# Kernel tuning notes

Hardware: AMD Instinct MI355X
Metric: run time of the kernel (lower is better)

## Reference

```python
import math
import jax, jax.numpy as jnp
from jax import lax
import numpy as np

D_MODEL = 1024
BATCH = 2
SEQ = 8192
DEPTH = 2

HEAD_DIM = 64
MIX_WIDTH = D_MODEL
N_MIXERS = 4
HEADS_PER_MIXER = MIX_WIDTH // (N_MIXERS * HEAD_DIM)
GROUP_WIDTH = HEADS_PER_MIXER * HEAD_DIM
N_HEADS_TOTAL = N_MIXERS * HEADS_PER_MIXER
QUERY_BLOCK = 128
NUM_BUCKETS = 32
REL_MAX_DIST = 2048
DILATED_CONFIGS = ((128, 1), (512, 4), (2048, 16))
SWA_WINDOW = 128
SWA_KV_HEADS = HEADS_PER_MIXER // 2
DIFF_QK_DIM = HEAD_DIM // 2
CMP_LEN = 32
CMP_STRIDE = 16
CMP_HIDDEN = 256
SLC_BLOCK = 64
SLC_TOPK = 16
NSA_WINDOW = 512
NSA_BRANCHES = 3
RMS_EPS = 1e-6
NEG_INF = -1e30
FORCE_SELECT = 1e9
TINY = 1e-30
PROJ_SIZES = (
    GROUP_WIDTH, GROUP_WIDTH, GROUP_WIDTH,
    GROUP_WIDTH, SWA_KV_HEADS * HEAD_DIM, SWA_KV_HEADS * HEAD_DIM,
    GROUP_WIDTH, GROUP_WIDTH, GROUP_WIDTH,
    GROUP_WIDTH, HEAD_DIM, HEAD_DIM, HEAD_DIM, HEAD_DIM, HEAD_DIM, HEAD_DIM,
    HEADS_PER_MIXER * NSA_BRANCHES,
    MIX_WIDTH,
)
PROJ_WIDTH = sum(PROJ_SIZES)


def rms_norm(t, g):
    tf = t.astype(jnp.float32)
    y = tf * lax.rsqrt(jnp.mean(tf * tf, axis=-1, keepdims=True) + RMS_EPS) * g.astype(jnp.float32)
    return y.astype(t.dtype)


def t5_bucket(dist):
    n = jnp.maximum(dist, 0)
    max_exact = NUM_BUCKETS // 2
    nf = jnp.maximum(n, 1).astype(jnp.float32)
    large = max_exact + (jnp.log(nf / max_exact) / math.log(REL_MAX_DIST / max_exact)
                         * (NUM_BUCKETS - max_exact)).astype(jnp.int32)
    large = jnp.minimum(large, NUM_BUCKETS - 1)
    return jnp.where(n < max_exact, n, large)


def rel_bias(dist, table_h):
    return jnp.take(table_h, t5_bucket(dist), axis=0).astype(jnp.float32)


def masked_probs(s, valid, sink=None):
    s = jnp.where(valid, s, NEG_INF)
    m = jnp.max(s, axis=-1, keepdims=True)
    if sink is not None:
        m = jnp.maximum(m, sink)
    p = jnp.exp(s - m) * valid
    den = jnp.sum(p, axis=-1, keepdims=True)
    if sink is not None:
        den = den + jnp.exp(sink - m)
    return p, m, den


def banded_attention(q, k, v, table_h, max_dist, dist_scale=1, sink=None):
    bt, nh, seq_len, dh = q.shape
    n_prev = -(-max_dist // QUERY_BLOCK)
    nb = -(-seq_len // QUERY_BLOCK)
    pad = nb * QUERY_BLOCK - seq_len
    pad_seq = lambda t: jnp.pad(t, ((0, 0), (0, 0), (0, pad), (0, 0))).reshape(bt, nh, nb, QUERY_BLOCK, dh)
    qb = pad_seq(q)
    front = ((0, 0), (0, 0), (n_prev, 0), (0, 0), (0, 0))
    kbp = jnp.pad(pad_seq(k), front)
    vbp = jnp.pad(pad_seq(v), front)
    kk = jnp.concatenate([kbp[:, :, i:i + nb] for i in range(n_prev + 1)], axis=3)
    vv = jnp.concatenate([vbp[:, :, i:i + nb] for i in range(n_prev + 1)], axis=3)
    s = jnp.einsum('bhnqd,bhnkd->bhnqk', qb, kk).astype(jnp.float32) * (dh ** -0.5)
    qi = jnp.arange(QUERY_BLOCK)
    kj = jnp.arange((n_prev + 1) * QUERY_BLOCK) - n_prev * QUERY_BLOCK
    dist = qi[:, None] - kj[None, :]
    kpos = jnp.arange(nb)[:, None] * QUERY_BLOCK + kj[None, :]
    valid = ((dist >= 0) & (dist <= max_dist))[None] & (kpos >= 0)[:, None, :]
    s = s + rel_bias(dist * dist_scale, table_h).transpose(2, 0, 1)[:, None]
    if sink is not None:
        sink = sink.astype(jnp.float32).reshape(-1, 1, 1, 1)
    p, m, den = masked_probs(s, valid, sink)
    o = jnp.einsum('bhnqk,bhnkd->bhnqd', p, vv.astype(jnp.float32)) / den
    lse = (m + jnp.log(den))[..., 0]
    o = o.reshape(bt, nh, nb * QUERY_BLOCK, dh)[:, :, :seq_len]
    lse = lse.reshape(bt, nh, nb * QUERY_BLOCK)[:, :, :seq_len]
    return o.astype(q.dtype), lse


def dilated_attention(q, k, v, table_h):
    b, nh, s, dh = q.shape
    outs, lses = [], []
    for window, rate in DILATED_CONFIGS:
        fold = lambda t: t.reshape(b, nh, s // rate, rate, dh).transpose(0, 3, 1, 2, 4).reshape(b * rate, nh, s // rate, dh)
        o, lse = banded_attention(fold(q), fold(k), fold(v), table_h, window // rate, dist_scale=rate)
        outs.append(o.reshape(b, rate, nh, s // rate, dh).transpose(0, 2, 3, 1, 4).reshape(b, nh, s, dh).astype(jnp.float32))
        lses.append(lse.reshape(b, rate, nh, s // rate).transpose(0, 2, 3, 1).reshape(b, nh, s))
    wts = jax.nn.softmax(jnp.stack(lses, axis=0), axis=0)
    return jnp.sum(wts[..., None] * jnp.stack(outs, axis=0), axis=0).astype(q.dtype)


def diff_attention(q, k, v, lam, table_h):
    b, nh, s, _, dq = q.shape
    dv = v.shape[-1]
    kpos = jnp.arange(s)
    vf = v.astype(jnp.float32)
    lam = lam.astype(jnp.float32)

    def block(n):
        qb = lax.dynamic_slice_in_dim(q, n * QUERY_BLOCK, QUERY_BLOCK, axis=2)
        sc = jnp.einsum('bhqcd,bhkcd->bhcqk', qb, k).astype(jnp.float32) * (dq ** -0.5)
        qpos = n * QUERY_BLOCK + jnp.arange(QUERY_BLOCK)
        dist = qpos[:, None] - kpos[None, :]
        sc = sc + rel_bias(dist, table_h).transpose(2, 0, 1)[:, None]
        p, _, den = masked_probs(sc, dist >= 0)
        p = p / den
        a = p[:, :, 0] - lam * p[:, :, 1]
        return jnp.einsum('bhqk,bhkd->bhqd', a, vf)

    o = lax.map(block, jnp.arange(s // QUERY_BLOCK))
    return o.transpose(1, 2, 0, 3, 4).reshape(b, nh, s, dv)


def compress(t, pos, w1, b1, w2, b2):
    b, s, dh = t.shape
    chunks = t.reshape(b, s // CMP_STRIDE, CMP_STRIDE, dh)
    blocks = jnp.concatenate([chunks[:, :-1], chunks[:, 1:]], axis=2) + pos
    blocks = blocks.reshape(b, blocks.shape[1], CMP_LEN * dh)
    return jax.nn.gelu(blocks @ w1 + b1) @ w2 + b2


def nsa_attention(q, k_c, v_c, k_s, v_s, k_w, v_w, gates, cmp_pos, cmp_w1, cmp_b1, cmp_w2, cmp_b2, k_gains, table_h):
    b, nh, s, dh = q.shape
    scale = dh ** -0.5
    kc = rms_norm(compress(k_c, cmp_pos[0], cmp_w1[0], cmp_b1[0], cmp_w2[0], cmp_b2[0]), k_gains[0])
    vc = compress(v_c, cmp_pos[1], cmp_w1[1], cmp_b1[1], cmp_w2[1], cmp_b2[1]).astype(jnp.float32)
    n_cmp = kc.shape[1]
    cmp_end = jnp.arange(n_cmp) * CMP_STRIDE + CMP_LEN - 1
    n_blk = s // SLC_BLOCK
    n_sel = min(SLC_TOPK, n_blk)
    blk_ids = jnp.arange(n_blk)
    overlap = ((cmp_end[:, None] - CMP_LEN + 1 < (blk_ids[None, :] + 1) * SLC_BLOCK)
               & (cmp_end[:, None] >= blk_ids[None, :] * SLC_BLOCK)).astype(jnp.float32)
    ks_blocks = rms_norm(k_s, k_gains[1]).reshape(b, n_blk, SLC_BLOCK, dh)
    vs_blocks = v_s.reshape(b, n_blk, SLC_BLOCK, dh)
    b_idx = jnp.arange(b)[:, None, None]

    def chunk(n):
        qb = lax.dynamic_slice_in_dim(q, n * QUERY_BLOCK, QUERY_BLOCK, axis=2)
        qpos = n * QUERY_BLOCK + jnp.arange(QUERY_BLOCK)
        cdist = qpos[:, None] - cmp_end[None, :]
        sc = jnp.einsum('bhqd,bcd->bhqc', qb, kc).astype(jnp.float32) * scale
        sc = sc + rel_bias(cdist, table_h).transpose(2, 0, 1)
        p, _, den = masked_probs(sc, cdist >= 0)
        p = p / jnp.maximum(den, TINY)
        o_cmp = jnp.einsum('bhqc,bcd->bhqd', p, vc)
        imp = jnp.einsum('bhqc,cj->bqj', p, overlap)
        cur = qpos // SLC_BLOCK
        forced = (blk_ids == 0) | (blk_ids == cur[:, None]) | (blk_ids == cur[:, None] - 1)
        imp = jnp.where(forced, FORCE_SELECT, jnp.where(blk_ids <= cur[:, None], imp, NEG_INF))
        _, idx = lax.top_k(imp, n_sel)
        ks = ks_blocks[b_idx, idx].reshape(b, QUERY_BLOCK, n_sel * SLC_BLOCK, dh)
        vs = vs_blocks[b_idx, idx].reshape(b, QUERY_BLOCK, n_sel * SLC_BLOCK, dh)
        kpos = (idx[..., None] * SLC_BLOCK + jnp.arange(SLC_BLOCK)).reshape(b, QUERY_BLOCK, n_sel * SLC_BLOCK)
        sdist = qpos[None, :, None] - kpos
        ss = jnp.einsum('bhqd,bqkd->bhqk', qb, ks).astype(jnp.float32) * scale
        ss = ss + jnp.moveaxis(rel_bias(sdist, table_h), -1, 1)
        p2, _, den2 = masked_probs(ss, (sdist >= 0)[:, None])
        o_slc = jnp.einsum('bhqk,bqkd->bhqd', p2, vs.astype(jnp.float32)) / den2
        return o_cmp, o_slc

    o_cmp, o_slc = lax.map(chunk, jnp.arange(s // QUERY_BLOCK))
    unblock = lambda o: o.transpose(1, 2, 0, 3, 4).reshape(b, nh, s, dh)
    kw = jnp.repeat(rms_norm(k_w, k_gains[2])[:, None], nh, axis=1)
    vw = jnp.repeat(v_w[:, None], nh, axis=1)
    o_win, _ = banded_attention(q, kw, vw, table_h, NSA_WINDOW - 1)
    g = jax.nn.sigmoid(gates.astype(jnp.float32))
    o = g[..., 0:1] * unblock(o_cmp) + g[..., 1:2] * unblock(o_slc) + g[..., 2:3] * o_win.astype(jnp.float32)
    return o.astype(q.dtype)


def setup_inputs(seed: int = 0) -> dict:
    key = jax.random.key(seed)
    ks = jax.random.split(key, 15)
    nrm = lambda k, shape, sc: sc * jax.random.normal(k, shape, jnp.float32)
    return {
        'x': nrm(ks[0], (BATCH, SEQ, D_MODEL), 1.0),
        'rel_bias_table': nrm(ks[1], (NUM_BUCKETS, N_HEADS_TOTAL), 0.5),
        'norm_w': 1.0 + nrm(ks[2], (DEPTH, D_MODEL), 0.02),
        'w_in': nrm(ks[3], (DEPTH, D_MODEL, PROJ_WIDTH), D_MODEL ** -0.5),
        'w_out': nrm(ks[4], (DEPTH, MIX_WIDTH, D_MODEL), MIX_WIDTH ** -0.5),
        'qk_gain': 1.0 + nrm(ks[5], (DEPTH, 8, HEAD_DIM), 0.02),
        'qk_gain_diff': 1.0 + nrm(ks[6], (DEPTH, 2, DIFF_QK_DIM), 0.02),
        'attn_sinks': nrm(ks[7], (DEPTH, HEADS_PER_MIXER), 1.0),
        'diff_lambda': nrm(ks[8], (DEPTH, 4, DIFF_QK_DIM), 0.1),
        'diff_subln': 1.0 + nrm(ks[9], (DEPTH, HEAD_DIM), 0.02),
        'cmp_pos': nrm(ks[10], (DEPTH, 2, CMP_LEN, HEAD_DIM), 0.02),
        'cmp_w1': nrm(ks[11], (DEPTH, 2, CMP_LEN * HEAD_DIM, CMP_HIDDEN), (CMP_LEN * HEAD_DIM) ** -0.5),
        'cmp_b1': nrm(ks[12], (DEPTH, 2, CMP_HIDDEN), 0.02),
        'cmp_w2': nrm(ks[13], (DEPTH, 2, CMP_HIDDEN, HEAD_DIM), CMP_HIDDEN ** -0.5),
        'cmp_b2': nrm(ks[14], (DEPTH, 2, HEAD_DIM), 0.02),
    }


def reference(x, rel_bias_table, norm_w, w_in, w_out, qk_gain, qk_gain_diff, attn_sinks, diff_lambda,
              diff_subln, cmp_pos, cmp_w1, cmp_b1, cmp_w2, cmp_b2):
    b, s, _ = x.shape
    split_points = np.cumsum(PROJ_SIZES)[:-1]
    tables = [rel_bias_table[:, m * HEADS_PER_MIXER:(m + 1) * HEADS_PER_MIXER] for m in range(N_MIXERS)]
# ... rest of the reference not shown
```

## Files before the change

kernel.hip:

```cpp
#include <hip/hip_runtime.h>
#include <stdint.h>
#include <math.h>

typedef unsigned short bf16_t;
__device__ __forceinline__ float bf2f(bf16_t v) { return __uint_as_float((unsigned)v << 16); }
__device__ __forceinline__ bf16_t f2bf(float f) { unsigned u = __float_as_uint(f); return (bf16_t)((u + 0x7fffu + ((u >> 16) & 1u)) >> 16); }

constexpr int NB = 2, S = 8192, DM = 1024, MROWS = NB * S, PW = 3724, HP = 3840;
constexpr int C_AQ = 0, C_AK = 256, C_AV = 512, C_BQ = 768, C_BK = 1024, C_BV = 1152, C_CQ = 1280, C_CK = 1536, C_CV = 1792,
              C_DQ = 2048, C_KC = 2304, C_VC = 2368, C_KS = 2432, C_VS = 2496, C_KW = 2560, C_VW = 2624, C_GT = 2688, C_SILU = 2816;
constexpr float EPS = 1e-6f;
__device__ __forceinline__ int opq(int v) { asm volatile("" : "+v"(v)); return v; }

__device__ __forceinline__ int t5_bucket(int n) {
    if (n < 16) return n < 0 ? 0 : n;
    int b = 16;
    b += (n >= 22); b += (n >= 30); b += (n >= 40); b += (n >= 54); b += (n >= 73); b += (n >= 99); b += (n >= 134); b += (n >= 182);
    b += (n >= 246); b += (n >= 332); b += (n >= 450); b += (n >= 609); b += (n >= 825); b += (n >= 1117); b += (n >= 1513);
    return b;
}

__device__ __forceinline__ void k_rmsnorm(const int wave, const int lane, const float* __restrict__ x, const float* __restrict__ g, bf16_t* __restrict__ xn) {
    if (wave >= MROWS) return;
    const float4* xr = (const float4*)(x + (size_t)wave * DM);
    float4 v[4]; float ss = 0.f;
#pragma unroll
    for (int j = 0; j < 4; ++j) { v[j] = xr[lane + 64 * j]; ss += (v[j].x * v[j].x + v[j].y * v[j].y) + (v[j].z * v[j].z + v[j].w * v[j].w); }
#pragma unroll
    for (int o = 1; o < 64; o <<= 1) ss += __shfl_xor(ss, o);
    const float rstd = rsqrtf(ss * (1.f / DM) + EPS);
#pragma unroll
    for (int j = 0; j < 4; ++j) {
        const float4 gg = ((const float4*)g)[lane + 64 * j];
        uint2 o; o.x = (unsigned)f2bf(v[j].x * rstd * gg.x) | ((unsigned)f2bf(v[j].y * rstd * gg.y) << 16);
        o.y = (unsigned)f2bf(v[j].z * rstd * gg.z) | ((unsigned)f2bf(v[j].w * rstd * gg.w) << 16);
        ((uint2*)(xn + (size_t)wave * DM))[lane + 64 * j] = o;
    }
}

template <int D>
__device__ __forceinline__ float dot_row(const float* q, const bf16_t* kr) {
    float s = 0.f;
#pragma unroll
    for (int c = 0; c < D / 8; ++c) {
        const uint4 r = *(const uint4*)(kr + 8 * c);
        s += q[8 * c + 0] * __uint_as_float(r.x << 16) + q[8 * c + 1] * __uint_as_float(r.x & 0xffff0000u);
        s += q[8 * c + 2] * __uint_as_float(r.y << 16) + q[8 * c + 3] * __uint_as_float(r.y & 0xffff0000u);
        s += q[8 * c + 4] * __uint_as_float(r.z << 16) + q[8 * c + 5] * __uint_as_float(r.z & 0xffff0000u);
        s += q[8 * c + 6] * __uint_as_float(r.w << 16) + q[8 * c + 7] * __uint_as_float(r.w & 0xffff0000u);
        if (c & 1) asm volatile("" ::: "memory");
    }
    return s;
}
__device__ __forceinline__ void os_step(float s, const bf16_t* vr, float& m, float& den, float* o) {
    const float mn = fmaxf(m, s), sc = __expf(m - mn), p = __expf(s - mn);
    den = den * sc + p; m = mn;
#pragma unroll
    for (int c = 0; c < 8; ++c) {
        const uint4 r = *(const uint4*)(vr + 8 * c);
        o[8 * c + 0] = o[8 * c + 0] * sc + p * __uint_as_float(r.x << 16); o[8 * c + 1] = o[8 * c + 1] * sc + p * __uint_as_float(r.x & 0xffff0000u);
        o[8 * c + 2] = o[8 * c + 2] * sc + p * __uint_as_float(r.y << 16); o[8 * c + 3] = o[8 * c + 3] * sc + p * __uint_as_float(r.y & 0xffff0000u);
        o[8 * c + 4] = o[8 * c + 4] * sc + p * __uint_as_float(r.z << 16); o[8 * c + 5] = o[8 * c + 5] * sc + p * __uint_as_float(r.z & 0xffff0000u);
        o[8 * c + 6] = o[8 * c + 6] * sc + p * __uint_as_float(r.w << 16); o[8 * c + 7] = o[8 * c + 7] * sc + p * __uint_as_float(r.w & 0xffff0000u);
        if (c & 1) asm volatile("" ::: "memory");
    }
}
template <int D>
__device__ __forceinline__ void load_q(float* q, const bf16_t* p) {
#pragma unroll
    for (int c = 0; c < D / 8; ++c) {
        const uint4 r = *(const uint4*)(p + 8 * c);
        q[8 * c + 0] = __uint_as_float(r.x << 16); q[8 * c + 1] = __uint_as_float(r.x & 0xffff0000u);
        q[8 * c + 2] = __uint_as_float(r.y << 16); q[8 * c + 3] = __uint_as_float(r.y & 0xffff0000u);
        q[8 * c + 4] = __uint_as_float(r.z << 16); q[8 * c + 5] = __uint_as_float(r.z & 0xffff0000u);
        q[8 * c + 6] = __uint_as_float(r.w << 16); q[8 * c + 7] = __uint_as_float(r.w & 0xffff0000u);
    }
}

#define LAS __attribute__((address_space(3)))
namespace pg8 {
#define PG8_LAS __attribute__((address_space(3)))
typedef unsigned short bf16_t;
typedef short bf16x8 __attribute__((ext_vector_type(8)));
typedef float f32x4 __attribute__((ext_vector_type(4)));
typedef unsigned u32x4 __attribute__((ext_vector_type(4)));
constexpr int BM = 256, BK = 64, HALF = 128, HTB = HALF * BK * 2  , STAGE_BYTES = 8 * HTB, NXCD = 8, WGM = 8;

__host__ __device__ __forceinline__ int lds_byte(int r, int c) { const int st = (r >> 4) * 2 + (c >> 5), rr = r & 15, cc = c & 31, ob = rr * 64 + cc * 2; return st * 1024 + (ob ^ (((ob >> 9) & 1) << 5)); }
// ... 172 lines not shown
        const int col0 = pn * BM + 64 * wc + 8 * fq;
#pragma unroll
        for (int ai = 0; ai < 2; ++ai)
#pragma unroll
            for (int m = 0; m < 4; ++m) {
                const int row = u.pm * BM + ai * HALF + wr * 64 + m * 16 + fr;
                f32x4 v[2][2];
                const float rsc = rowss ? rsqrtf((float)((const unsigned long long*)rowss)[row] * (1.f / (1048576.f * 1024.f)) + 1e-6f) : 1.f;
#pragma unroll
                for (int bj = 0; bj < 2; ++bj)
#pragma unroll
                    for (int n = 0; n < 2; ++n) v[bj][n] = acc[ai][bj][m][n] * rsc;
                if (mode == 1 || mode == 2) {
                    float s0 = 0.f, s1 = 0.f;
#pragma unroll
                    for (int n = 0; n < 2; ++n) {
                        s0 += v[0][n][0] * v[0][n][0] + v[0][n][1] * v[0][n][1] + v[0][n][2] * v[0][n][2] + v[0][n][3] * v[0][n][3];
                        s1 += v[1][n][0] * v[1][n][0] + v[1][n][1] * v[1][n][1] + v[1][n][2] * v[1][n][2] + v[1][n][3] * v[1][n][3];
                    }
                    s0 += __shfl_xor(s0, 16); s0 += __shfl_xor(s0, 32);
                    s1 += __shfl_xor(s1, 16); s1 += __shfl_xor(s1, 32);
                    float r0, r1;
                    if (mode == 1) { r0 = r1 = rsqrtf((s0 + s1) * (1.f / 64.f) + 1e-6f) * qs; }
                    else { r0 = rsqrtf(s0 * (1.f / 32.f) + 1e-6f) * qs; r1 = rsqrtf(s1 * (1.f / 32.f) + 1e-6f) * qs; }
#pragma unroll
                    for (int n = 0; n < 2; ++n) { v[0][n] = v[0][n] * r0 * gv[0][n]; v[1][n] = v[1][n] * r1 * gv[1][n]; }
                } else if (mode == 3) {
#pragma unroll
                    for (int bj = 0; bj < 2; ++bj)
#pragma unroll
                        for (int n = 0; n < 2; ++n)
#pragma unroll
                            for (int e = 0; e < 4; ++e) { const float x = v[bj][n][e]; v[bj][n][e] = x * __builtin_amdgcn_rcpf(1.f + __expf(-x)); }
                } else if (mode == 4) {
#pragma unroll
                    for (int bj = 0; bj < 2; ++bj)
#pragma unroll
                        for (int n = 0; n < 2; ++n)
#pragma unroll
                            for (int e = 0; e < 4; ++e) { const float x = v[bj][n][e]; v[bj][n][e] = __builtin_amdgcn_rcpf(1.f + __expf(-x)); }
                }
                bf16_t* rowp = H + (size_t)row * 3840 + col0;
#pragma unroll
                for (int bj = 0; bj < 2; ++bj) {
                    u32x4 w; w.x = cvt_pk_bf16(v[bj][0][0], v[bj][0][1]); w.y = cvt_pk_bf16(v[bj][0][2], v[bj][0][3]);
                    w.z = cvt_pk_bf16(v[bj][1][0], v[bj][1][1]); w.w = cvt_pk_bf16(v[bj][1][2], v[bj][1][3]);
                    *(u32x4*)(rowp + 32 * bj) = w;
                }
            }
    }
};
struct EpiOut {
    static constexpr bool PERM = false, AFTER_DRAIN = false;
    const float* xprev; float* out;
    PG8_LAS float* exch;
    bf16_t* xn; const float* gnext; float* rowss;
    __device__ __forceinline__ void operator()(const f32x4 (&acc)[2][2][4][2], const Unit& u, int wr, int wc, int fr, int fq) const {
        const int col0 = u.pn * BM + wc * 32 + 4 * fq;
        f32x4 gn[2][2];
#pragma unroll
        for (int bj = 0; bj < 2; ++bj)
#pragma unroll
            for (int n = 0; n < 2; ++n) gn[bj][n] = xn ? *(const f32x4*)(gnext + col0 + bj * HALF + n * 16) : (f32x4){0.f, 0.f, 0.f, 0.f};
#pragma unroll
        for (int ai = 0; ai < 2; ++ai)
#pragma unroll
            for (int m = 0; m < 4; ++m) {
                const int row = u.pm * BM + ai * HALF + wr * 64 + m * 16 + fr;
                const size_t off = (size_t)row * 1024 + col0;
                float ss = 0.f;
#pragma unroll
                for (int bj = 0; bj < 2; ++bj)
#pragma unroll
                    for (int n = 0; n < 2; ++n) {
                        const f32x4 b = *(const f32x4*)(xprev + off + bj * HALF + n * 16);
                        const f32x4 v = b + acc[ai][bj][m][n];
                        *(f32x4*)(out + off + bj * HALF + n * 16) = v;
                        if (xn) {
                            ss += (v[0] * v[0] + v[1] * v[1]) + (v[2] * v[2] + v[3] * v[3]);
                            const f32x4 w = v * gn[bj][n];
                            uint2 o; o.x = cvt_pk_bf16(w[0], w[1]); o.y = cvt_pk_bf16(w[2], w[3]);
                            *(uint2*)(xn + off + bj * HALF + n * 16) = o;
                        }
                    }
                if (xn) {
                    ss += __shfl_xor(ss, 16); ss += __shfl_xor(ss, 32);
                    if (fq == 0) exch[(ai * HALF + wr * 64 + m * 16 + fr) * 4 + wc] = ss;
                }
            }
        if (xn) {
            asm volatile("s_waitcnt lgkmcnt(0)" ::: "memory"); __builtin_amdgcn_s_barrier(); asm volatile("" ::: "memory");
            if (wc == 0) {
                const int lane = fq * 16 + fr;
#pragma unroll
                for (int k = 0; k < 2; ++k) {
                    const int rl = k * HALF + wr * 64 + lane;
                    const f32x4 p = *(const PG8_LAS f32x4*)(exch + rl * 4);
                    const float tot = (p[0] + p[1]) + (p[2] + p[3]);
                    atomicAdd((unsigned long long*)rowss + (u.pm * BM + rl), (unsigned long long)(tot * 1048576.f + 0.5f));
                }
            }
        }
    }
};
}

template <int MODE>
__device__ __forceinline__ void p0_transpose_item(const float* __restrict__ W, bf16_t* __restrict__ WT, LAS float* scr, int item, int lane, int KR = 1024, int NC = 1024) {
    const int NSRC = MODE == 0 ? 3724 : NC, NG = MODE == 0 ? 120 : NC / 32;
    const int kb = item / NG, nb = item % NG, k0 = 64 * kb, hc0 = 32 * nb;
    const int hc = hc0 + (lane & 31);
    int src = hc;
    if (MODE == 0) src = hc < 2700 ? hc : (hc < 2816 ? -1 : hc - 116);
#pragma unroll 8
    for (int i = 0; i < 32; ++i) { const int kk = 2 * i + (lane >> 5); scr[kk * 33 + (lane & 31)] = src >= 0 ? W[(size_t)(k0 + kk) * NSRC + src] : 0.f; }
    asm volatile("s_waitcnt lgkmcnt(0)" ::: "memory");
    const int c = lane & 7;
#pragma unroll
    for (int j = 0; j < 4; ++j) {
        const int n = (lane >> 3) + 8 * j; const LAS float* s = scr + (8 * c) * 33 + n;
        const int hcn = hc0 + n;
        int drow = hcn;
        if (MODE == 0) drow = (hcn & ~255) + ((hcn >> 5) & 1) * 128 + ((hcn >> 6) & 3) * 32 + (hcn & 31);
        uint4 o; o.x = (unsigned)f2bf(s[0]) | ((unsigned)f2bf(s[33]) << 16); o.y = (unsigned)f2bf(s[66]) | ((unsigned)f2bf(s[99]) << 16);
        o.z = (unsigned)f2bf(s[132]) | ((unsigned)f2bf(s[165]) << 16); o.w = (unsigned)f2bf(s[198]) | ((unsigned)f2bf(s[231]) << 16);
        if (MODE == 2) { const int k = k0 + 8 * c; *(uint4*)(WT + ((size_t)((((drow >> 5) * 8 + (k >> 8)) * 16 + ((k >> 4) & 15)) * 64 + ((k >> 3) & 1) * 32 + (drow & 31))) * 8) = o; }
        else *(uint4*)(WT + (size_t)drow * KR + k0 + 8 * c) = o;
    }
    asm volatile("s_waitcnt lgkmcnt(0)" ::: "memory");
}

namespace att {
typedef short bf16x8 __attribute__((ext_vector_type(8)));
typedef short v4i16 __attribute__((ext_vector_type(4)));
typedef float f32x16 __attribute__((ext_vector_type(16)));
typedef float f32x2_t __attribute__((ext_vector_type(2)));
typedef __bf16 bf16x2_t __attribute__((ext_vector_type(2)));
typedef unsigned u32x4 __attribute__((ext_vector_type(4)));
typedef float f32x4 __attribute__((ext_vector_type(4)));
__device__ __forceinline__ unsigned cvtpk(float lo, float hi) { f32x2_t v = {lo, hi}; bf16x2_t b = __builtin_convertvector(v, bf16x2_t); return __builtin_bit_cast(unsigned, b); }
__device__ __forceinline__ int crow(int r, int h) { return (r & 3) + 8 * (r >> 2) + 4 * h; }
constexpr float LOG2E = 1.4426950408889634f;
constexpr int L_KV = 0, KVB = 16384  , L_TAB = 32768  , L_WSCR = 83968  , L_IMP = 92160  , L_Q = 124928, L_SEL = 125184  , L_SB = 126464  ;

struct StageRegs { u32x4 k, v; };
__device__ __forceinline__ void stage_load(StageRegs& sr, const bf16_t* kp, const bf16_t* vp, bool valid, int ch) {
    sr.k = (u32x4){0u, 0u, 0u, 0u}; sr.v = sr.k;
    if (valid) { sr.k = *(const u32x4*)(kp + ch * 8); sr.v = *(const u32x4*)(vp + ch * 8); }
}
__device__ __forceinline__ void stage_write(LAS unsigned char* buf, const StageRegs& sr, int row, int ch) {
    *(LAS u32x4*)(buf + row * 128 + ((ch ^ (row & 7)) << 4)) = sr.k;
    *(LAS u32x4*)(buf + 8192 + (ch >> 2) * 4096 + row * 64 + (ch & 3) * 16) = sr.v;
}
__device__ __forceinline__ f32x16 load_tab16(const LAS float* tbl, int TSP, int jb) {
    const int sh = jb & 3; const LAS float* tp = tbl + sh * TSP + (jb - sh);
    const f32x4 t0 = *(const LAS f32x4*)(tp), t1 = *(const LAS f32x4*)(tp + 8), t2 = *(const LAS f32x4*)(tp + 16), t3 = *(const LAS f32x4*)(tp + 24);
    return (f32x16){t0[0], t0[1], t0[2], t0[3], t1[0], t1[1], t1[2], t1[3], t2[0], t2[1], t2[2], t2[3], t3[0], t3[1], t3[2], t3[3]};
}
__device__ __forceinline__ float exp_sum16(f32x16& acc) {
    float sa = 0.f, sb = 0.f;
#pragma unroll
    for (int r = 0; r < 16; r += 2) {
        acc[r] = __builtin_amdgcn_exp2f(acc[r]); acc[r + 1] = __builtin_amdgcn_exp2f(acc[r + 1]);
        sa += acc[r]; asm volatile("" : "+v"(sa)); sb += acc[r + 1]; asm volatile("" : "+v"(sb));
    }
    return sa + sb;
}
__device__ __forceinline__ f32x16 splat16(float v) { return (f32x16){v, v, v, v, v, v, v, v, v, v, v, v, v, v, v, v}; }
// ... 687 lines not shown
        sum = 0u; cnt = 0u; mine = 0u;
#pragma unroll
        for (unsigned j = 0; j < 16; ++j) { const unsigned c = xb_ld(&bar[XB_XCNT(j)]); sum += c; cnt += (c > 0u) ? 1u : 0u; mine = (j == x) ? c : mine; }
        if (sum == G) break;
        __builtin_amdgcn_s_sleep(1);
        if ((++sp & 255u) == 0u) { if (xb_ld(&bar[XB_TMO])) break; if (sp > XB_SPIN_CAP) { atomicAdd(&bar[XB_TMO], 1u); break; } }
    }
    nloc = mine > 0u ? mine : 1u; nx = cnt > 0u ? cnt : 1u;
}
__device__ __forceinline__ void xcd_barrier(const XcdBarrier& b) {
    asm volatile("s_waitcnt vmcnt(0)" ::: "memory");
    __syncthreads();
    if (threadIdx.x == 0) {
        unsigned* bar = b.bar;
        __builtin_amdgcn_s_waitcnt(0);
        unsigned nloc = b.st[0], nx = b.st[1];
        if (nloc == 0u) { xcd_barrier_complete(bar, b.x, nloc, nx); b.st[0] = nloc; b.st[1] = nx; }
        const unsigned old = xb_add(&bar[XB_XSUB(b.x)], 1u);
        const unsigned gen = old / nloc;
        if (old + 1u == (gen + 1u) * nloc) {
            __builtin_amdgcn_fence(__ATOMIC_RELEASE, "agent");
            asm volatile("s_waitcnt vmcnt(0)" ::: "memory");
            const unsigned og = xb_add(&bar[XB_TOP], 1u);
            const unsigned tg = og / nx;
            if (og + 1u == (tg + 1u) * nx) xb_add(&bar[XB_TOPGEN], 1u);
            else XB_SPIN(xb_ld(&bar[XB_TOPGEN]) == tg, bar);
            __builtin_amdgcn_fence(__ATOMIC_ACQUIRE, "agent");
            xb_add(&bar[XB_XGEN(b.x)], 1u);
            asm volatile("s_waitcnt vmcnt(0)" ::: "memory");
        } else {
            XB_SPIN(xb_ld(&bar[XB_XGEN(b.x)]) == gen, bar);
            __builtin_amdgcn_fence(__ATOMIC_ACQUIRE, "agent");
            asm volatile("s_waitcnt vmcnt(0)" ::: "memory");
        }
    }
    __syncthreads();
}

constexpr int NT = 512, LDS_BYTES = 147456, MISC_OFF = 131072 + 320;
#ifndef R_C
#define R_C 1
#endif
#ifndef R_D
#define R_D 1
#endif
#ifndef R_AB
#define R_AB 1
#endif
#ifndef R_G1
#define R_G1 1
#endif
constexpr size_t MiB = 1u << 20;
constexpr size_t WS_CTL = 0, CTL_ZERO_BYTES = 65536;
constexpr size_t WS_NSCR = 184 * MiB;
constexpr size_t WS_H = 2 * MiB, WS_XN = 124 * MiB, WS_T0 = 158 * MiB, WS_IMP = 208 * MiB, WS_SEL = 217 * MiB, WS_HID = 218 * MiB, WS_KC = 221 * MiB, WS_VC = 222 * MiB, WS_WIN = 224 * MiB, WS_WOUT = 240 * MiB, WS_MX = 1 * MiB, WS_DA = 245 * MiB, WS_CW1 = 246 * MiB, WS_CW2 = 250 * MiB, WS_RSS = 251 * MiB;

struct Args { const float* in[15]; float* out; unsigned char* ws; };

__global__ void __launch_bounds__(NT, 2) mega_fwd(Args args) {
    extern __shared__ __attribute__((aligned(16))) unsigned char lds[];
    const int tid = threadIdx.x, lane = tid & 63, wid = tid >> 6;
    const int G = gridDim.x, bid = blockIdx.x;
    volatile LAS unsigned* MISC = (volatile LAS unsigned*)((LAS unsigned char*)lds + MISC_OFF);
    if (tid < 32) MISC[tid] = 0u;
    __syncthreads();
    unsigned char* ws = args.ws;
    XcdBarrier bar = xcd_barrier_post((unsigned*)(ws + WS_CTL) + 4096, MISC + 8);
    const float* x = args.in[0]; const float* tab = args.in[1]; const float* norm_w = args.in[2];
    const float* w_in = args.in[3]; const float* w_out = args.in[4]; const float* qk_gain = args.in[5];
    const float* qk_gain_diff = args.in[6]; const float* sinks = args.in[7]; const float* diff_lambda = args.in[8];
    const float* diff_subln = args.in[9]; const float* cmp_pos = args.in[10]; const float* cmp_w1 = args.in[11];
    const float* cmp_b1 = args.in[12]; const float* cmp_w2 = args.in[13]; const float* cmp_b2 = args.in[14];
    float* out = args.out;
    bf16_t* H = (bf16_t*)(ws + WS_H);
    bf16_t* XN = (bf16_t*)(ws + WS_XN); bf16_t* Y = XN;
    float* T0 = (float*)(ws + WS_T0);
    float* OC = T0; float* OS_ = T0 + (size_t)MROWS * 256; float* OW = T0 + (size_t)MROWS * 512; float* CT = T0;
    float* IMP = (float*)(ws + WS_IMP); unsigned* SEL = (unsigned*)(ws + WS_SEL); float* HID = (float*)(ws + WS_HID);
    float* KC = (float*)(ws + WS_KC); float* VC = (float*)(ws + WS_VC);
    const int GT = G * NT, GW = G * 8;
    bf16_t* WinT = (bf16_t*)(ws + WS_WIN); bf16_t* WoutT = (bf16_t*)(ws + WS_WOUT);
#define GRID_BAR() do { XcdBarrier b2_ = bar; asm volatile("" : "+s"(b2_.x)); xcd_barrier(b2_); } while (0)
    {
        LAS float* scr = (LAS float*)((LAS unsigned char*)lds + wid * 16384);
        const int gw0 = bid * 8 + wid;
        constexpr int I_IN = 16 * 120, I_OUT = 16 * 32, I_C1 = 32 * 8, I_C2 = 4 * 2, I_L = I_IN + I_OUT + 2 * I_C1 + 2 * I_C2, NITEMS = 2 * I_L;
        bf16_t* CW1T = (bf16_t*)(ws + WS_CW1); bf16_t* CW2T = (bf16_t*)(ws + WS_CW2);
        for (int it = gw0; it < NITEMS; it += GW) {
            const int l = it / I_L; int r = it % I_L;
            if (r < I_IN) { p0_transpose_item<0>(w_in + (size_t)l * DM * PW, WinT + (size_t)l * HP * DM, scr, r, lane); continue; } r -= I_IN;
            if (r < I_OUT) { p0_transpose_item<1>(w_out + (size_t)l * DM * DM, WoutT + (size_t)l * DM * DM, scr, r, lane); continue; } r -= I_OUT;
            if (r < 2 * I_C1) { const int kv = r / I_C1; p0_transpose_item<2>(cmp_w1 + (size_t)(l * 2 + kv) * 2048 * 256, CW1T + (size_t)(l * 2 + kv) * 256 * 2048, scr, r % I_C1, lane, 2048, 256); continue; } r -= 2 * I_C1;
            { const int kv = r / I_C2; p0_transpose_item<1>(cmp_w2 + (size_t)(l * 2 + kv) * 256 * 64, CW2T + (size_t)(l * 2 + kv) * 64 * 256, scr, r % I_C2, lane, 256, 64); }
        }
        if (bid == 1 && tid < 256) { bf16_t* KCb = (bf16_t*)(ws + WS_KC); KCb[(size_t)(tid >> 6) * 512 * 64 + 511 * 64 + (tid & 63)] = 0; }
        for (int w = gw0; w < MROWS; w += GW) k_rmsnorm(w, lane, x, norm_w, XN);
        for (int v = bid * NT + tid; v < MROWS; v += GT) ((unsigned long long*)(ws + WS_RSS))[v] = 0ull;
        if (bid == 0 && wid == 0) {
            float* MX = (float*)(ws + WS_MX);
            for (int l = 0; l < 2; ++l) {
                float mg[8];
#pragma unroll
                for (int i = 0; i < 8; ++i) { float v = fabsf(qk_gain[l * 512 + i * 64 + lane]);
#pragma unroll
                    for (int o = 1; o < 64; o <<= 1) v = fmaxf(v, __shfl_xor(v, o));
                    mg[i] = v; }
                float md0 = lane < 32 ? fabsf(qk_gain_diff[l * 64 + lane]) : 0.f, md1 = lane < 32 ? fabsf(qk_gain_diff[l * 64 + 32 + lane]) : 0.f;
#pragma unroll
                for (int o = 1; o < 64; o <<= 1) { md0 = fmaxf(md0, __shfl_xor(md0, o)); md1 = fmaxf(md1, __shfl_xor(md1, o)); }
                for (int gh = 0; gh < 16; ++gh) {
                    float mb = lane < 32 ? fabsf(tab[lane * 16 + gh]) : 0.f;
#pragma unroll
                    for (int o = 1; o < 64; o <<= 1) mb = fmaxf(mb, __shfl_xor(mb, o));
                    const int grp = gh >> 2, hh = gh & 3; float Mv;
                    if (grp == 0) Mv = 8.f * mg[0] * mg[1] + mb;
                    else if (grp == 1) Mv = fmaxf(8.f * mg[2] * mg[3] + mb, sinks[l * 4 + hh]);
                    else if (grp == 2) Mv = 5.656854249f * md0 * md1 + mb;
                    else Mv = 8.f * mg[4] * fmaxf(mg[5], fmaxf(mg[6], mg[7])) + mb;
                    if (lane == 0) MX[l * 16 + gh] = Mv;
                }
                float s1 = lane < 32 ? diff_lambda[l * 128 + lane] * diff_lambda[l * 128 + 32 + lane] : 0.f;
                float s2 = lane < 32 ? diff_lambda[l * 128 + 64 + lane] * diff_lambda[l * 128 + 96 + lane] : 0.f;
#pragma unroll
                for (int o = 1; o < 64; o <<= 1) { s1 += __shfl_xor(s1, o); s2 += __shfl_xor(s2, o); }
                const float lambda_init = 0.8f - 0.6f * expf(-0.3f * (float)l);
                if (lane == 0) { MX[32 + l] = expf(s1) - expf(s2) + lambda_init; MX[34 + l] = lambda_init; }
            }
        }
    }
    GRID_BAR();
#pragma unroll 1
    for (int l = 0; l < 2; ++l) {
        const float* xprev = l == 0 ? x : out;
        { pg8::Gemm g{XN, WinT + (size_t)l * HP * DM, MROWS, HP, DM}; pg8::StaticOrder So; So.init(MROWS, HP, G, bid);
          pg8::EpiProj E{H, qk_gain + l * 512, qk_gain_diff + l * 64, l == 0 ? nullptr : (const float*)(ws + WS_RSS)};
          for (int rep = 0; rep < R_G1; ++rep) pg8::gemm_phase<pg8::EpiProj, pg8::StaticOrder, true, true>((LAS unsigned char*)lds, g, So, E); }
        GRID_BAR();
        {
            const float* MX = (const float*)(ws + WS_MX);
            bf16_t* OA = (bf16_t*)(ws + WS_T0); float* DA = (float*)(ws + WS_DA);
            bf16_t* KCb = (bf16_t*)(ws + WS_KC);
            const bf16_t* CW1T = (const bf16_t*)(ws + WS_CW1); const bf16_t* CW2T = (const bf16_t*)(ws + WS_CW2);
            LAS unsigned* qw = (LAS unsigned*)((LAS unsigned char*)lds + att::L_Q);
            unsigned* qctr = (unsigned*)(ws + WS_CTL) + 8192 + 128 * l;
            unsigned* cdone = qctr + 64;
            constexpr int B0 = 64, B1 = B0 + 160 * R_C, B2 = B1 + 256 * R_D, B3 = B2 + 96 * R_C, B4 = B3 + 768 * R_AB, NUV = B4 + 256 * R_AB;
            for (;;) {
                if (opq(threadIdx.x) == 0) *qw = atomicAdd(qctr, 1u);
                __syncthreads();
                const int uv = (int)*qw;
                __syncthreads();
                if (uv >= NUV) break;
                int u;
                if (uv < B0) u = uv; else if (uv < B1) u = 64 + (uv - B0) / R_C; else if (uv < B2) u = 224 + (uv - B1) / R_D; else if (uv < B3) u = 480 + (uv - B2) / R_C;
                else if (uv < B4) u = 576 + (uv - B3) / R_AB; else u = 1344 + (uv - B4) / R_AB;
                if (u < 64) {
                    const int kv = u >> 5, b = (u >> 4) & 1, rt = u & 15;
                    att::CmpArgs P; P.Hb = H + (size_t)b * S * HP; P.col = kv == 0 ? C_KC : C_VC; P.rt = rt;
                    P.pos = cmp_pos + (size_t)(l * 2 + kv) * 2048; P.W1T = CW1T + (size_t)(l * 2 + kv) * 256 * 2048; P.b1 = cmp_b1 + (l * 2 + kv) * 256;
                    P.W2T = CW2T + (size_t)(l * 2 + kv) * 64 * 256; P.b2 = cmp_b2 + (l * 2 + kv) * 64; P.gain = kv == 0 ? qk_gain + l * 512 + 5 * 64 : nullptr;
                    P.OUT = KCb + (size_t)(kv * NB + b) * 512 * 64;
                    att::cmp_unit((LAS unsigned char*)lds, P);
                    asm volatile("s_waitcnt vmcnt(0)" ::: "memory");
                    __syncthreads();
                    if (opq(threadIdx.x) == 64) { __builtin_amdgcn_fence(__ATOMIC_RELEASE, "agent"); asm volatile("s_waitcnt vmcnt(0)" ::: "memory");
                        __hip_atomic_fetch_add(cdone, 1u, __ATOMIC_RELAXED, __HIP_MEMORY_SCOPE_AGENT); }
                    __syncthreads();
                } else if ((u >= 64 && u < 224) || (u >= 480 && u < 576)) {
                    int qb, bh;
                    if (u < 224) { qb = 31 - ((u - 64) >> 3); bh = (u - 64) & 7; } else { qb = 11 - ((u - 480) >> 3); bh = (u - 480) & 7; }
                    const int b = bh >> 2, hd = bh & 3;
                    att::DiffArgs P; P.Hb = H + (size_t)b * S * HP; P.hd = hd; P.qb = qb; P.brow = (size_t)b * S;
                    P.bias = tab + 8 + hd; P.M = MX[l * 16 + 8 + hd]; P.lam = MX[32 + l]; P.lambda_init = MX[34 + l]; P.subln = diff_subln + l * 64; P.Y = Y;
                    att::diff_unit((LAS unsigned char*)lds, P);
                } else if (u < 480) {
                    const int idx = u - 224, qb64 = 127 - (idx >> 1), b = idx & 1;
                    att::NsaArgs P; P.Hb = H + (size_t)b * S * HP; P.brow = (size_t)b * S; P.qb = qb64;
                    P.KC = KCb + (size_t)(0 * NB + b) * 512 * 64; P.VC = KCb + (size_t)(1 * NB + b) * 512 * 64;
                    P.bias = tab + 12; P.Mv = MX + l * 16 + 12; P.Y = Y; P.cdone = cdone; P.scr = (float*)(ws + WS_NSCR) + (size_t)bid * 16384;
                    att::nsa_unit((LAS unsigned char*)lds, P);
                } else if (u < 1344) {
                    const int v = u - 576, cfg = v >> 8, b = (v >> 7) & 1, hd = (v >> 5) & 3, ti = v & 31;
                    const int rate = cfg == 0 ? 1 : (cfg == 1 ? 4 : 16), tpc = 32 / rate;
                    att::BandArgs P; P.Hb = H + (size_t)b * S * HP; P.cq = C_AQ + 64 * hd; P.ck = C_AK + 64 * hd; P.cv = C_AV + 64 * hd;
                    P.rate = rate; P.cls = ti / tpc; P.f0 = (ti % tpc) * 256; P.maxd = 128; P.bias = tab + hd; P.M = MX[l * 16 + hd]; P.sinkterm = 0.f;
                    P.OA = OA + (size_t)cfg * MROWS * 256; P.DA = DA + (size_t)cfg * MROWS * 4; P.Y = nullptr; P.ycol = 0; P.hd = hd; P.brow = (size_t)b * S;
                    att::banded_unit<0>((LAS unsigned char*)lds, P);
                } else {
                    const int v = u - 1344, b = (v >> 7) & 1, hd = (v >> 5) & 3, ti = v & 31;
                    att::BandArgs P; P.Hb = H + (size_t)b * S * HP; P.cq = C_BQ + 64 * hd; P.ck = C_BK + 64 * (hd >> 1); P.cv = C_BV + 64 * (hd >> 1);
                    P.rate = 1; P.cls = 0; P.f0 = ti * 256; P.maxd = 127; P.bias = tab + 4 + hd; P.M = MX[l * 16 + 4 + hd];
                    P.sinkterm = __expf(sinks[l * 4 + hd] - P.M);
                    P.OA = nullptr; P.DA = nullptr; P.Y = Y; P.ycol = 256 + 64 * hd; P.hd = hd; P.brow = (size_t)b * S;
                    att::banded_unit<1>((LAS unsigned char*)lds, P);
                }
            }
        }
        GRID_BAR();
        {
            const bf16_t* OA = (const bf16_t*)(ws + WS_T0); const float* DA = (const float*)(ws + WS_DA);
            for (int v = (bid * NT + opq(threadIdx.x)); v < MROWS * 32; v += GT) {
                const int row = v >> 5, hd = (v >> 3) & 3, c8 = v & 7;
                float acc8[8] = {0.f, 0.f, 0.f, 0.f, 0.f, 0.f, 0.f, 0.f}; float dsum = 0.f;
#pragma unroll
                for (int cfg = 0; cfg < 3; ++cfg) {
                    const float dn = DA[((size_t)cfg * MROWS + row) * 4 + hd]; dsum += dn;
                    const uint4 r4 = *(const uint4*)(OA + ((size_t)cfg * MROWS + row) * 256 + hd * 64 + c8 * 8);
                    acc8[0] += dn * __uint_as_float(r4.x << 16); acc8[1] += dn * __uint_as_float(r4.x & 0xffff0000u);
                    acc8[2] += dn * __uint_as_float(r4.y << 16); acc8[3] += dn * __uint_as_float(r4.y & 0xffff0000u);
                    acc8[4] += dn * __uint_as_float(r4.z << 16); acc8[5] += dn * __uint_as_float(r4.z & 0xffff0000u);
                    acc8[6] += dn * __uint_as_float(r4.w << 16); acc8[7] += dn * __uint_as_float(r4.w & 0xffff0000u);
                }
                const float inv = 1.f / dsum;
                const uint4 s4 = *(const uint4*)(H + (size_t)row * HP + C_SILU + hd * 64 + c8 * 8);
                uint4 o4;
                o4.x = (unsigned)f2bf(acc8[0] * inv * __uint_as_float(s4.x << 16)) | ((unsigned)f2bf(acc8[1] * inv * __uint_as_float(s4.x & 0xffff0000u)) << 16);
                o4.y = (unsigned)f2bf(acc8[2] * inv * __uint_as_float(s4.y << 16)) | ((unsigned)f2bf(acc8[3] * inv * __uint_as_float(s4.y & 0xffff0000u)) << 16);
                o4.z = (unsigned)f2bf(acc8[4] * inv * __uint_as_float(s4.z << 16)) | ((unsigned)f2bf(acc8[5] * inv * __uint_as_float(s4.z & 0xffff0000u)) << 16);
                o4.w = (unsigned)f2bf(acc8[6] * inv * __uint_as_float(s4.w << 16)) | ((unsigned)f2bf(acc8[7] * inv * __uint_as_float(s4.w & 0xffff0000u)) << 16);
                *(uint4*)(Y + (size_t)row * DM + hd * 64 + c8 * 8) = o4;
            }
        }
        GRID_BAR();
        { pg8::Gemm g{Y, WoutT + (size_t)l * DM * DM, MROWS, DM, DM}; pg8::StaticOrder So; So.init(MROWS, DM, G, bid);
          pg8::EpiOut E{xprev, out, (LAS float*)((LAS unsigned char*)lds + 132096), l == 0 ? XN : nullptr, norm_w + DM, (float*)(ws + WS_RSS)};
          pg8::gemm_phase<pg8::EpiOut, pg8::StaticOrder, true, true>((LAS unsigned char*)lds, g, So, E); }
        if (l == 0) GRID_BAR();
    }
}

extern "C" void kernel_launch(void* const* d_in, const int* in_sizes, int n_in, void* d_out, int out_size, void* d_ws, size_t ws_size, hipStream_t stream) {
    static int grid = 0;
    if (grid == 0) {
        int dev = 0, cus = 0;
        (void)hipGetDevice(&dev);
        (void)hipDeviceGetAttribute(&cus, hipDeviceAttributeMultiprocessorCount, dev);
        (void)hipFuncSetAttribute((const void*)mega_fwd, hipFuncAttributeMaxDynamicSharedMemorySize, LDS_BYTES);
        grid = cus > 0 ? cus : 256;
    }
    (void)hipMemsetAsync((char*)d_ws + WS_CTL, 0, CTL_ZERO_BYTES, stream);
    Args a{};
    for (int i = 0; i < 15; ++i) a.in[i] = (const float*)d_in[i];
    a.out = (float*)d_out; a.ws = (unsigned char*)d_ws;
    hipLaunchKernelGGL(mega_fwd, dim3(grid), dim3(NT), LDS_BYTES, stream, a);
}
```

Before: 1.174 ms.

## Fold RMSNorm gain into w_in and keep mid-trunk residual in bf16

The RMSNorm gain is now multiplied into the transposed w_in weights during preprocessing, so neither the standalone norm nor the layer-0 output epilogue has to read the gain. The layer-0 output epilogue stores only a bf16 copy of the residual; it no longer writes the fp32 residual plus a separate normalized bf16 copy. Layer 1 uses that bf16 residual both as its projection input and as the residual base in its final epilogue. Attention scratch buffers move into the output buffer, because the new bf16 residual area overlaps their old workspace slot. This cuts global memory traffic between layers, at the cost of rounding the layer-0 residual to bf16, which may reduce output accuracy.

```diff
diff --git a/kernel.hip b/kernel.hip
--- a/kernel.hip
+++ b/kernel.hip
@@ -31,9 +31,8 @@
     const float rstd = rsqrtf(ss * (1.f / DM) + EPS);
 #pragma unroll
     for (int j = 0; j < 4; ++j) {
-        const float4 gg = ((const float4*)g)[lane + 64 * j];
-        uint2 o; o.x = (unsigned)f2bf(v[j].x * rstd * gg.x) | ((unsigned)f2bf(v[j].y * rstd * gg.y) << 16);
-        o.y = (unsigned)f2bf(v[j].z * rstd * gg.z) | ((unsigned)f2bf(v[j].w * rstd * gg.w) << 16);
+        uint2 o; o.x = (unsigned)f2bf(v[j].x * rstd) | ((unsigned)f2bf(v[j].y * rstd) << 16);
+        o.y = (unsigned)f2bf(v[j].z * rstd) | ((unsigned)f2bf(v[j].w * rstd) << 16);
         ((uint2*)(xn + (size_t)wave * DM))[lane + 64 * j] = o;
     }
 }
@@ -312,16 +311,14 @@
 };
 struct EpiOut {
     static constexpr bool PERM = false, AFTER_DRAIN = false;
-    const float* xprev; float* out;
+    const float* xprev32;
+    const bf16_t* xprev16;
+    float* out;
     PG8_LAS float* exch;
-    bf16_t* xn; const float* gnext; float* rowss;
+    bf16_t* x1b; float* rowss;
     __device__ __forceinline__ void operator()(const f32x4 (&acc)[2][2][4][2], const Unit& u, int wr, int wc, int fr, int fq) const {
         const int col0 = u.pn * BM + wc * 32 + 4 * fq;
-        f32x4 gn[2][2];
-#pragma unroll
-        for (int bj = 0; bj < 2; ++bj)
-#pragma unroll
-            for (int n = 0; n < 2; ++n) gn[bj][n] = xn ? *(const f32x4*)(gnext + col0 + bj * HALF + n * 16) : (f32x4){0.f, 0.f, 0.f, 0.f};
+        const bool first = xprev32 != nullptr;
 #pragma unroll
         for (int ai = 0; ai < 2; ++ai)
 #pragma unroll
@@ -333,22 +330,24 @@
                 for (int bj = 0; bj < 2; ++bj)
 #pragma unroll
                     for (int n = 0; n < 2; ++n) {
-                        const f32x4 b = *(const f32x4*)(xprev + off + bj * HALF + n * 16);
-                        const f32x4 v = b + acc[ai][bj][m][n];
-                        *(f32x4*)(out + off + bj * HALF + n * 16) = v;
-                        if (xn) {
+                        if (first) {
+                            const f32x4 b = *(const f32x4*)(xprev32 + off + bj * HALF + n * 16);
+                            const f32x4 v = b + acc[ai][bj][m][n];
                             ss += (v[0] * v[0] + v[1] * v[1]) + (v[2] * v[2] + v[3] * v[3]);
-                            const f32x4 w = v * gn[bj][n];
-                            uint2 o; o.x = cvt_pk_bf16(w[0], w[1]); o.y = cvt_pk_bf16(w[2], w[3]);
-                            *(uint2*)(xn + off + bj * HALF + n * 16) = o;
+                            uint2 o; o.x = cvt_pk_bf16(v[0], v[1]); o.y = cvt_pk_bf16(v[2], v[3]);
+                            *(uint2*)(x1b + off + bj * HALF + n * 16) = o;
+                        } else {
+                            const uint2 r = *(const uint2*)(xprev16 + off + bj * HALF + n * 16);
+                            const f32x4 b = (f32x4){__uint_as_float(r.x << 16), __uint_as_float(r.x & 0xffff0000u), __uint_as_float(r.y << 16), __uint_as_float(r.y & 0xffff0000u)};
+                            *(f32x4*)(out + off + bj * HALF + n * 16) = b + acc[ai][bj][m][n];
                         }
                     }
-                if (xn) {
+                if (first) {
                     ss += __shfl_xor(ss, 16); ss += __shfl_xor(ss, 32);
                     if (fq == 0) exch[(ai * HALF + wr * 64 + m * 16 + fr) * 4 + wc] = ss;
                 }
             }
-        if (xn) {
+        if (first) {
             asm volatile("s_waitcnt lgkmcnt(0)" ::: "memory"); __builtin_amdgcn_s_barrier(); asm volatile("" ::: "memory");
             if (wc == 0) {
                 const int lane = fq * 16 + fr;
@@ -366,14 +365,14 @@
 }
 
 template <int MODE>
-__device__ __forceinline__ void p0_transpose_item(const float* __restrict__ W, bf16_t* __restrict__ WT, LAS float* scr, int item, int lane, int KR = 1024, int NC = 1024) {
+__device__ __forceinline__ void p0_transpose_item(const float* __restrict__ W, bf16_t* __restrict__ WT, LAS float* scr, int item, int lane, int KR = 1024, int NC = 1024, const float* __restrict__ gk = nullptr) {
     const int NSRC = MODE == 0 ? 3724 : NC, NG = MODE == 0 ? 120 : NC / 32;
     const int kb = item / NG, nb = item % NG, k0 = 64 * kb, hc0 = 32 * nb;
     const int hc = hc0 + (lane & 31);
     int src = hc;
     if (MODE == 0) src = hc < 2700 ? hc : (hc < 2816 ? -1 : hc - 116);
 #pragma unroll 8
-    for (int i = 0; i < 32; ++i) { const int kk = 2 * i + (lane >> 5); scr[kk * 33 + (lane & 31)] = src >= 0 ? W[(size_t)(k0 + kk) * NSRC + src] : 0.f; }
+    for (int i = 0; i < 32; ++i) { const int kk = 2 * i + (lane >> 5); float wv = src >= 0 ? W[(size_t)(k0 + kk) * NSRC + src] : 0.f; if (MODE == 0) wv *= gk[k0 + kk]; scr[kk * 33 + (lane & 31)] = wv; }
     asm volatile("s_waitcnt lgkmcnt(0)" ::: "memory");
     const int c = lane & 7;
 #pragma unroll
@@ -1167,7 +1166,8 @@
 #endif
 constexpr size_t MiB = 1u << 20;
 constexpr size_t WS_CTL = 0, CTL_ZERO_BYTES = 65536;
-constexpr size_t WS_NSCR = 184 * MiB;
+constexpr size_t WS_X1B = 158 * MiB;
+constexpr size_t OUT_OA = 0, OUT_NSCR = 24 * MiB;
 constexpr size_t WS_H = 2 * MiB, WS_XN = 124 * MiB, WS_T0 = 158 * MiB, WS_IMP = 208 * MiB, WS_SEL = 217 * MiB, WS_HID = 218 * MiB, WS_KC = 221 * MiB, WS_VC = 222 * MiB, WS_WIN = 224 * MiB, WS_WOUT = 240 * MiB, WS_MX = 1 * MiB, WS_DA = 245 * MiB, WS_CW1 = 246 * MiB, WS_CW2 = 250 * MiB, WS_RSS = 251 * MiB;
 
 struct Args { const float* in[15]; float* out; unsigned char* ws; };
@@ -1203,7 +1203,7 @@
         bf16_t* CW1T = (bf16_t*)(ws + WS_CW1); bf16_t* CW2T = (bf16_t*)(ws + WS_CW2);
         for (int it = gw0; it < NITEMS; it += GW) {
             const int l = it / I_L; int r = it % I_L;
-            if (r < I_IN) { p0_transpose_item<0>(w_in + (size_t)l * DM * PW, WinT + (size_t)l * HP * DM, scr, r, lane); continue; } r -= I_IN;
+            if (r < I_IN) { p0_transpose_item<0>(w_in + (size_t)l * DM * PW, WinT + (size_t)l * HP * DM, scr, r, lane, 1024, 1024, norm_w + l * DM); continue; } r -= I_IN;
             if (r < I_OUT) { p0_transpose_item<1>(w_out + (size_t)l * DM * DM, WoutT + (size_t)l * DM * DM, scr, r, lane); continue; } r -= I_OUT;
             if (r < 2 * I_C1) { const int kv = r / I_C1; p0_transpose_item<2>(cmp_w1 + (size_t)(l * 2 + kv) * 2048 * 256, CW1T + (size_t)(l * 2 + kv) * 256 * 2048, scr, r % I_C1, lane, 2048, 256); continue; } r -= 2 * I_C1;
             { const int kv = r / I_C2; p0_transpose_item<1>(cmp_w2 + (size_t)(l * 2 + kv) * 256 * 64, CW2T + (size_t)(l * 2 + kv) * 64 * 256, scr, r % I_C2, lane, 256, 64); }
@@ -1246,14 +1246,14 @@
     GRID_BAR();
 #pragma unroll 1
     for (int l = 0; l < 2; ++l) {
-        const float* xprev = l == 0 ? x : out;
-        { pg8::Gemm g{XN, WinT + (size_t)l * HP * DM, MROWS, HP, DM}; pg8::StaticOrder So; So.init(MROWS, HP, G, bid);
+        bf16_t* X1B = (bf16_t*)(ws + WS_X1B);
+        { pg8::Gemm g{l == 0 ? XN : X1B, WinT + (size_t)l * HP * DM, MROWS, HP, DM}; pg8::StaticOrder So; So.init(MROWS, HP, G, bid);
           pg8::EpiProj E{H, qk_gain + l * 512, qk_gain_diff + l * 64, l == 0 ? nullptr : (const float*)(ws + WS_RSS)};
           for (int rep = 0; rep < R_G1; ++rep) pg8::gemm_phase<pg8::EpiProj, pg8::StaticOrder, true, true>((LAS unsigned char*)lds, g, So, E); }
         GRID_BAR();
         {
             const float* MX = (const float*)(ws + WS_MX);
-            bf16_t* OA = (bf16_t*)(ws + WS_T0); float* DA = (float*)(ws + WS_DA);
+            bf16_t* OA = (bf16_t*)((unsigned char*)out + OUT_OA); float* DA = (float*)(ws + WS_DA);
             bf16_t* KCb = (bf16_t*)(ws + WS_KC);
             const bf16_t* CW1T = (const bf16_t*)(ws + WS_CW1); const bf16_t* CW2T = (const bf16_t*)(ws + WS_CW2);
             LAS unsigned* qw = (LAS unsigned*)((LAS unsigned char*)lds + att::L_Q);
@@ -1292,7 +1292,7 @@
                     const int idx = u - 224, qb64 = 127 - (idx >> 1), b = idx & 1;
                     att::NsaArgs P; P.Hb = H + (size_t)b * S * HP; P.brow = (size_t)b * S; P.qb = qb64;
                     P.KC = KCb + (size_t)(0 * NB + b) * 512 * 64; P.VC = KCb + (size_t)(1 * NB + b) * 512 * 64;
-                    P.bias = tab + 12; P.Mv = MX + l * 16 + 12; P.Y = Y; P.cdone = cdone; P.scr = (float*)(ws + WS_NSCR) + (size_t)bid * 16384;
+                    P.bias = tab + 12; P.Mv = MX + l * 16 + 12; P.Y = Y; P.cdone = cdone; P.scr = (float*)((unsigned char*)out + OUT_NSCR) + (size_t)bid * 16384;
                     att::nsa_unit((LAS unsigned char*)lds, P);
                 } else if (u < 1344) {
                     const int v = u - 576, cfg = v >> 8, b = (v >> 7) & 1, hd = (v >> 5) & 3, ti = v & 31;
@@ -1313,7 +1313,7 @@
         }
         GRID_BAR();
         {
-            const bf16_t* OA = (const bf16_t*)(ws + WS_T0); const float* DA = (const float*)(ws + WS_DA);
+            const bf16_t* OA = (const bf16_t*)((unsigned char*)out + OUT_OA); const float* DA = (const float*)(ws + WS_DA);
             for (int v = (bid * NT + opq(threadIdx.x)); v < MROWS * 32; v += GT) {
                 const int row = v >> 5, hd = (v >> 3) & 3, c8 = v & 7;
                 float acc8[8] = {0.f, 0.f, 0.f, 0.f, 0.f, 0.f, 0.f, 0.f}; float dsum = 0.f;
@@ -1338,7 +1338,7 @@
         }
         GRID_BAR();
         { pg8::Gemm g{Y, WoutT + (size_t)l * DM * DM, MROWS, DM, DM}; pg8::StaticOrder So; So.init(MROWS, DM, G, bid);
-          pg8::EpiOut E{xprev, out, (LAS float*)((LAS unsigned char*)lds + 132096), l == 0 ? XN : nullptr, norm_w + DM, (float*)(ws + WS_RSS)};
+          pg8::EpiOut E{l == 0 ? x : nullptr, X1B, out, (LAS float*)((LAS unsigned char*)lds + 132096), X1B, (float*)(ws + WS_RSS)};
           pg8::gemm_phase<pg8::EpiOut, pg8::StaticOrder, true, true>((LAS unsigned char*)lds, g, So, E); }
         if (l == 0) GRID_BAR();
     }
```

Result: no change. 1.158 ms (-1.3%).
